# Optimization experiments

Measured on AMD Instinct MI355X. Metric: run time of the kernel, lower is better.

The kernel has to match this reference:

```python
"""One inference step of a hybrid streaming encoder trunk with parallel head groups.

Each layer (pre-norm, adaLN-conditioned, single mixer sub-layer):
  shift, scale, gate = split(c @ w_ada + b_ada)
  h = RMSNorm(x) * (1 + scale) + shift
  [xin, b, cg, z_conv | q, k, v, z_attn] = h @ w_in     (one combined input projection)
  conv head group : a = b * dwconv3_causal(cg * xin) * silu(z_conv)        (D_CONV channels)
  attn head group : o = chunk-band attention (own chunk + 8 previous chunks of CHUNK frames,
                        learned per-head bias on clipped relative distance) * silu(z_attn)
  x = x + gate * (concat[a, o] @ w_out)                  (one output projection)
Final: y = RMSNorm(x) * g_final.

Inputs:
  x_prompt   (BATCH, SEQ, D_MODEL)        first frames of new streams, positions 0..SEQ-1
  x_sample   (DEC_BATCH, DEC_SEQ, D_MODEL) next frames of running streams, positions PAST_LEN..
  cache_k, cache_v (DEPTH, DEC_BATCH, min(512, PAST_LEN), N_HEADS, HEAD_DIM)  newest past K/V rows
  cache_conv (DEPTH, DEC_BATCH, CONV_WIDTH - 1, D_CONV)  last conv-input rows (cg * xin)
  c_prompt (BATCH, D_MODEL), c_sample (DEC_BATCH, D_MODEL)  conditioning vectors
  weights: g_norm (DEPTH, D), w_ada (DEPTH, D, 3D), b_ada (DEPTH, 3D), w_in (DEPTH, D, W_IN_COLS),
           conv_w (DEPTH, CONV_WIDTH, D_CONV), conv_b (DEPTH, D_CONV),
           rel_bias (DEPTH, N_HEADS, 2*MAX_REL+1), w_out (DEPTH, D_MIX, D), g_final (D,)
Returns (y_prompt, y_sample, new_k_prompt, new_v_prompt, new_conv_prompt,
         new_k_sample, new_v_sample, new_conv_sample):
  y_prompt        (BATCH, SEQ, D_MODEL)
  y_sample        (DEC_BATCH, DEC_SEQ, D_MODEL)
  new_k_prompt    (DEPTH, BATCH, min(512, SEQ), N_HEADS, HEAD_DIM)   newest K rows of the prompt
  new_v_prompt    (DEPTH, BATCH, min(512, SEQ), N_HEADS, HEAD_DIM)
  new_conv_prompt (DEPTH, BATCH, CONV_WIDTH - 1, D_CONV)
  new_k_sample    (DEPTH, DEC_BATCH, DEC_SEQ, N_HEADS, HEAD_DIM)     K rows of the new frames
  new_v_sample    (DEPTH, DEC_BATCH, DEC_SEQ, N_HEADS, HEAD_DIM)
  new_conv_sample (DEPTH, DEC_BATCH, CONV_WIDTH - 1, D_CONV)         updated conv buffer
"""
import jax, jax.numpy as jnp
from jax import lax

D_MODEL = 4096
BATCH = 1
SEQ = 16384
DEPTH = 1
DEC_BATCH = 32
DEC_SEQ = 32
PAST_LEN = 1024

CHUNK = 64
N_PAST_CHUNKS = 8
BAND_PAST = N_PAST_CHUNKS * CHUNK
BAND = BAND_PAST + CHUNK
D_MIX = D_MODEL
D_CONV = D_MIX // 2
D_ATTN = D_MIX - D_CONV
HEAD_DIM = 128
N_HEADS = D_ATTN // HEAD_DIM
CONV_WIDTH = 3
MAX_REL = 256
NORM_EPS = 1e-6
ATTN_SCALE = HEAD_DIM ** -0.5
ADA_INIT = 0.2
IN_SPLITS = (D_CONV, 2 * D_CONV, 3 * D_CONV, 4 * D_CONV,
             4 * D_CONV + D_ATTN, 4 * D_CONV + 2 * D_ATTN, 4 * D_CONV + 3 * D_ATTN)
W_IN_COLS = 4 * D_CONV + 4 * D_ATTN


def rmsnorm(x, g):
    xf = x.astype(jnp.float32)
    xf = xf * lax.rsqrt(jnp.mean(xf * xf, axis=-1, keepdims=True) + NORM_EPS)
    return xf.astype(x.dtype) * g


def branch_inputs(x, c, g_norm, w_ada, b_ada, w_in):
    mod = (c @ w_ada + b_ada)[:, None, :]
    shift, scale, gate = jnp.split(mod, 3, axis=-1)
    h = rmsnorm(x, g_norm) * (1 + scale) + shift
    parts = jnp.split(h @ w_in, IN_SPLITS, axis=-1)
    return parts, gate


def depthwise_conv(u_ext, conv_w, conv_b):
    t = u_ext.shape[1] - (CONV_WIDTH - 1)
    out = conv_b
    for i in range(CONV_WIDTH):
        out = out + conv_w[i] * u_ext[:, i:i + t]
    return out


def rel_bias_lookup(rel_bias, rel):
    return rel_bias[:, jnp.clip(rel, -MAX_REL, MAX_REL) + MAX_REL]


def band_attention(q, k, v, bias, mask):
    s = jnp.einsum('bqhd,bkhd->bhqk', q, k).astype(jnp.float32) * ATTN_SCALE + bias.astype(jnp.float32)
    if mask is not None:
        s = jnp.where(mask, s, -jnp.inf)
    p = jax.nn.softmax(s, axis=-1).astype(v.dtype)
    return jnp.einsum('bhqk,bkhd->bqhd', p, v)


def merge(x, a, o, z_conv, z_attn, gate, w_out):
    mixed = jnp.concatenate([a * jax.nn.silu(z_conv), o * jax.nn.silu(z_attn)], axis=-1)
    return x + gate * (mixed @ w_out)


def prompt_layer(x, c, g_norm, w_ada, b_ada, w_in, conv_w, conv_b, rel_bias, w_out):
    bsz, seq, _ = x.shape
    (xin, bg, cg, z_conv, q, k, v, z_attn), gate = branch_inputs(x, c, g_norm, w_ada, b_ada, w_in)
    u = cg * xin
    u_ext = jnp.pad(u, ((0, 0), (CONV_WIDTH - 1, 0), (0, 0)))
    a = bg * depthwise_conv(u_ext, conv_w, conv_b)
    n_chunks = seq // CHUNK
    q, k, v = (t.reshape(bsz, seq, N_HEADS, HEAD_DIM) for t in (q, k, v))
    pad = ((0, 0), (BAND_PAST, 0), (0, 0), (0, 0))
    kp, vp = jnp.pad(k, pad), jnp.pad(v, pad)
    offs = jnp.arange(BAND)
    bias = rel_bias_lookup(rel_bias, jnp.arange(CHUNK)[:, None] + BAND_PAST - offs[None, :])
    q_chunks = jnp.moveaxis(q.reshape(bsz, n_chunks, CHUNK, N_HEADS, HEAD_DIM), 1, 0)

    def one_chunk(args):
        ci, qc = args
        start = ci * CHUNK
        kb = lax.dynamic_slice_in_dim(kp, start, BAND, axis=1)
        vb = lax.dynamic_slice_in_dim(vp, start, BAND, axis=1)
        mask = (start - BAND_PAST + offs >= 0)[None, :]
        return band_attention(qc, kb, vb, bias, mask)

    o = lax.map(one_chunk, (jnp.arange(n_chunks), q_chunks))
    o = jnp.moveaxis(o, 0, 1).reshape(bsz, seq, D_ATTN)
    x_new = merge(x, a, o, z_conv, z_attn, gate, w_out)
    rows = min(BAND_PAST, seq)
    return x_new, k[:, seq - rows:], v[:, seq - rows:], u[:, seq - (CONV_WIDTH - 1):]


def sample_layer(x, c, cache_k, cache_v, cache_conv, g_norm, w_ada, b_ada, w_in, conv_w, conv_b, rel_bias, w_out):
    bsz, t, _ = x.shape
    (xin, bg, cg, z_conv, q, k, v, z_attn), gate = branch_inputs(x, c, g_norm, w_ada, b_ada, w_in)
    u = cg * xin
    u_ext = jnp.concatenate([cache_conv, u], axis=1)
    a = bg * depthwise_conv(u_ext, conv_w, conv_b)
    q, k, v = (z.reshape(bsz, t, N_HEADS, HEAD_DIM) for z in (q, k, v))
    r = cache_k.shape[1]
    kc = jnp.concatenate([cache_k, k], axis=1)
    vc = jnp.concatenate([cache_v, v], axis=1)
    bias = rel_bias_lookup(rel_bias, r + jnp.arange(t)[:, None] - jnp.arange(r + t)[None, :])
    o = band_attention(q, kc, vc, bias, None).reshape(bsz, t, D_ATTN)
    x_new = merge(x, a, o, z_conv, z_attn, gate, w_out)
    return x_new, k, v, u_ext[:, -(CONV_WIDTH - 1):]


def setup_inputs(seed: int = 0) -> dict:
    key = jax.random.key(seed)
    ks = jax.random.split(key, 16)
    f32 = jnp.float32
    r = min(BAND_PAST, PAST_LEN)
    nrm = lambda k, s: jax.random.normal(k, s, f32)
    return {
        'x_prompt': nrm(ks[0], (BATCH, SEQ, D_MODEL)),
        'x_sample': nrm(ks[1], (DEC_BATCH, DEC_SEQ, D_MODEL)),
        'cache_k': nrm(ks[2], (DEPTH, DEC_BATCH, r, N_HEADS, HEAD_DIM)),
        'cache_v': nrm(ks[3], (DEPTH, DEC_BATCH, r, N_HEADS, HEAD_DIM)),
        'cache_conv': nrm(ks[4], (DEPTH, DEC_BATCH, CONV_WIDTH - 1, D_CONV)),
        'c_prompt': nrm(ks[5], (BATCH, D_MODEL)),
        'c_sample': nrm(ks[6], (DEC_BATCH, D_MODEL)),
        'g_norm': 1.0 + 0.01 * nrm(ks[7], (DEPTH, D_MODEL)),
        'w_ada': ADA_INIT * D_MODEL ** -0.5 * nrm(ks[8], (DEPTH, D_MODEL, 3 * D_MODEL)),
        'b_ada': 0.02 * nrm(ks[9], (DEPTH, 3 * D_MODEL)),
        'w_in': D_MODEL ** -0.5 * nrm(ks[10], (DEPTH, D_MODEL, W_IN_COLS)),
        'conv_w': CONV_WIDTH ** -0.5 * nrm(ks[11], (DEPTH, CONV_WIDTH, D_CONV)),
        'conv_b': 0.01 * nrm(ks[12], (DEPTH, D_CONV)),
        'rel_bias': 0.5 * nrm(ks[13], (DEPTH, N_HEADS, 2 * MAX_REL + 1)),
        'w_out': D_MIX ** -0.5 * nrm(ks[14], (DEPTH, D_MIX, D_MODEL)),
        'g_final': 1.0 + 0.01 * nrm(ks[15], (D_MODEL,)),
    }


def reference(x_prompt, x_sample, cache_k, cache_v, cache_conv, c_prompt, c_sample,
              g_norm, w_ada, b_ada, w_in, conv_w, conv_b, rel_bias, w_out, g_final):
    xp, xs = x_prompt, x_sample
    kp_l, vp_l, up_l, ks_l, vs_l, us_l = [], [], [], [], [], []
    for l in range(DEPTH):
        xp, kp, vp, up = prompt_layer(xp, c_prompt, g_norm[l], w_ada[l], b_ada[l], w_in[l],
                                      conv_w[l], conv_b[l], rel_bias[l], w_out[l])
        xs, kn, vn, un = sample_layer(xs, c_sample, cache_k[l], cache_v[l], cache_conv[l],
                                      g_norm[l], w_ada[l], b_ada[l], w_in[l],
                                      conv_w[l], conv_b[l], rel_bias[l], w_out[l])
        kp_l.append(kp); vp_l.append(vp); up_l.append(up)
        ks_l.append(kn); vs_l.append(vn); us_l.append(un)
    y_prompt = rmsnorm(xp, g_final)
    y_sample = rmsnorm(xs, g_final)
    return (y_prompt, y_sample, jnp.stack(kp_l), jnp.stack(vp_l), jnp.stack(up_l),
            jnp.stack(ks_l), jnp.stack(vs_l), jnp.stack(us_l))
```

## Files before the change

kernel.hip:

```cpp
#include <hip/hip_runtime.h>
#include <cstdio>
#include <cstdint>

#ifndef MK_N_LAUNCHES
#define MK_N_LAUNCHES 1
#endif
constexpr int N_LAUNCHES = MK_N_LAUNCHES;
constexpr int PER_PHASE = 6;

constexpr int DM = 4096, MP = 16384, NSB = 32, NST = 32, MS = NSB * NST, MT = MP + MS;
constexpr int LDK = DM + 64;
constexpr int NIN = 16384, DC = 2048, DA = 2048, NH = 16, HD = 128;
constexpr int KPITCH = 576;
constexpr int KROWS = MP + NSB * KPITCH;
constexpr float NORM_EPS = 1e-6f;
constexpr float LOG2E = 1.4426950408889634f;
constexpr float QSCALE = 0.08838834764831845f * LOG2E;
constexpr size_t O_YP = 0, O_YS = (size_t)MP * DM, O_KP = O_YS + (size_t)MS * DM, O_VP = O_KP + 512 * 2048, O_CP = O_VP + 512 * 2048, O_KS = O_CP + 2 * 2048,
                 O_VS = O_KS + (size_t)MS * 2048, O_CS = O_VS + (size_t)MS * 2048, O_END = O_CS + (size_t)NSB * 2 * 2048;
static_assert(O_END == 77729792, "output size");

namespace pg8 {
#define PG8_LAS __attribute__((address_space(3)))
typedef unsigned short bf16_t;
typedef short bf16x8 __attribute__((ext_vector_type(8)));
typedef float f32x4 __attribute__((ext_vector_type(4)));
typedef unsigned u32x4 __attribute__((ext_vector_type(4)));
constexpr int BM = 256, BK = 64, HALF = 128, HTB = HALF * BK * 2  , STAGE_BYTES = 8 * HTB, NXCD = 8, WGM = 8;

__host__ __device__ __forceinline__ int lds_byte(int r, int c) { const int st = (r >> 4) * 2 + (c >> 5), rr = r & 15, cc = c & 31, ob = rr * 64 + cc * 2; return st * 1024 + (ob ^ (((ob >> 9) & 1) << 5)); }
__host__ __device__ __forceinline__ void stage_rc(int b, int& R, int& C) { const int st = b / 1024, sb = b % 1024, swz = sb ^ (((sb >> 9) & 1) << 5); R = (st >> 1) * 16 + swz / 64; C = (st & 1) * 32 + (swz % 64) / 2; }
__host__ __device__ __forceinline__ int perm32(int rho) { const int n = rho >> 4, i = rho & 15; return 8 * (i >> 2) + 4 * n + (i & 3); }

struct Unit { int pm, pn, kb, nt, part; };
struct Gemm { const bf16_t* A; const bf16_t* Bt; int M, N, K, ld;
#if defined(PROBE_GEMM)
    int probe;
#endif
};

struct StaticOrder {
    int nM, nN, nwg, G, c, nK;
#if defined(PROBE_HOT)
    int hot;
#endif
    __host__ __device__ void init(int M, int N, int K, int G_, int c_) { nM = M / BM; nN = N / BM; nK = K / BK; nwg = nM * nN; G = G_; c = c_;
#if defined(PROBE_HOT)
        hot = 0;
#endif
    }
    __host__ __device__ bool next(int i, Unit& u) const {
        const long L = (long)i * G + c; if (L >= nwg) return false;
#if defined(PROBE_HOT)
        if (hot) { const int l = c >> 3; u.pm = l & 7; u.pn = (l >> 3) + PROBE_HOT - 1; return true; }
#endif
        int wgid = (int)L; { const int q = nwg / NXCD, r = nwg % NXCD, xcd = wgid % NXCD, off = wgid / NXCD; wgid = (xcd < r ? xcd * (q + 1) : r * (q + 1) + (xcd - r) * q) + off; }
        const int nig = WGM * nN, gid = wgid / nig, fm = gid * WGM, gsz = (nM - fm) < WGM ? (nM - fm) : WGM;
        u.pm = fm + ((wgid % nig) % gsz); u.pn = (wgid % nig) / gsz; u.kb = 0; u.nt = nK; u.part = -1; return true;
    }
    __device__ __forceinline__ void a_ready(const Unit&) const {}
    __device__ __forceinline__ void done(const Unit&) const {}
};
__device__ __forceinline__ unsigned cvt_pk_bf16(float lo, float hi) { unsigned r; asm volatile("v_cvt_pk_bf16_f32 %0, %1, %2" : "=v"(r) : "v"(lo), "v"(hi)); return r; }
typedef float f32x2 __attribute__((ext_vector_type(2)));
__device__ __forceinline__ float silu_f(float x) { return x * __builtin_amdgcn_rcpf(1.0f + __builtin_amdgcn_exp2f(-1.4426950408889634f * x)); }
__device__ __forceinline__ f32x4 silu4(f32x4 v) { f32x4 r; r[0] = silu_f(v[0]); r[1] = silu_f(v[1]); r[2] = silu_f(v[2]); r[3] = silu_f(v[3]); return r; }
__device__ __forceinline__ u32x4 pack8(f32x4 v0, f32x4 v1) { u32x4 w; w.x = cvt_pk_bf16(v0[0], v0[1]); w.y = cvt_pk_bf16(v0[2], v0[3]); w.z = cvt_pk_bf16(v1[0], v1[1]); w.w = cvt_pk_bf16(v1[2], v1[3]); return w; }
__device__ __forceinline__ int krow_of(int row) { return row < MP ? row : MP + ((row - MP) >> 5) * KPITCH + 512 + (row & 31); }

struct EpiIn {
    static constexpr bool PERM = true, AFTER_DRAIN = false;
    bf16_t *U, *G, *Q, *SZ, *KA, *VA; float* out;
    __device__ __forceinline__ void operator()(const f32x4 (&acc)[2][2][4][2], const Unit& u, int wr, int wc, int fr, int fq) const {
        const int pn = u.pn, row0 = u.pm * BM + wr * 64 + fr;
        if (pn < 32) {
            const int col = (pn & 15) * 128 + wc * 32 + 8 * fq;
            if (pn < 16) {
#pragma unroll
                for (int ai = 0; ai < 2; ++ai)
#pragma unroll
                    for (int m = 0; m < 4; ++m) { const int row = row0 + ai * HALF + m * 16;
                        const f32x4 v0 = acc[ai][0][m][0] * acc[ai][1][m][0], v1 = acc[ai][0][m][1] * acc[ai][1][m][1];
                        *(u32x4*)(U + (size_t)row * DC + col) = pack8(v0, v1);
                        if (u.pm >= 63) { long o = -1;
                            if (row >= MP) { const int t = row & 31; if (t >= 30) o = (long)O_CS + (long)((((row - MP) >> 5) * 2 + (t - 30)) * 2048); }
                            else if (row >= MP - 2) o = (long)O_CP + (long)((row - (MP - 2)) * 2048);
                            if (o >= 0) { *(f32x4*)(out + o + col) = v0; *(f32x4*)(out + o + col + 4) = v1; } } }
            } else {
#pragma unroll
                for (int ai = 0; ai < 2; ++ai)
#pragma unroll
                    for (int m = 0; m < 4; ++m) { const int row = row0 + ai * HALF + m * 16;
                        const f32x4 v0 = acc[ai][0][m][0] * silu4(acc[ai][1][m][0]), v1 = acc[ai][0][m][1] * silu4(acc[ai][1][m][1]);
                        *(u32x4*)(G + (size_t)row * DC + col) = pack8(v0, v1); }
            }
        } else {
            const int part = (pn - 32) >> 3, colp = ((pn - 32) & 7) * 256 + wc * 32 + 8 * fq;
            if (part == 0) {
#pragma unroll
                for (int ai = 0; ai < 2; ++ai)
#pragma unroll
                    for (int m = 0; m < 4; ++m) { const int row = row0 + ai * HALF + m * 16;
#pragma unroll
                        for (int bj = 0; bj < 2; ++bj) *(u32x4*)(Q + (size_t)row * DA + colp + bj * HALF) = pack8(acc[ai][bj][m][0] * QSCALE, acc[ai][bj][m][1] * QSCALE); }
            } else if (part == 3) {
#pragma unroll
                for (int ai = 0; ai < 2; ++ai)
#pragma unroll
                    for (int m = 0; m < 4; ++m) { const int row = row0 + ai * HALF + m * 16;
#pragma unroll
                        for (int bj = 0; bj < 2; ++bj) *(u32x4*)(SZ + (size_t)row * DA + colp + bj * HALF) = pack8(silu4(acc[ai][bj][m][0]), silu4(acc[ai][bj][m][1])); }
            } else {
                bf16_t* dst = part == 1 ? KA : VA;
                float* odp = out + (part == 1 ? O_KP : O_VP); float* ods = out + (part == 1 ? O_KS : O_VS);
#pragma unroll
                for (int ai = 0; ai < 2; ++ai)
#pragma unroll
                    for (int m = 0; m < 4; ++m) { const int row = row0 + ai * HALF + m * 16; const size_t kr = (size_t)krow_of(row);
#pragma unroll
                        for (int bj = 0; bj < 2; ++bj) { *(u32x4*)(dst + kr * DA + colp + bj * HALF) = pack8(acc[ai][bj][m][0], acc[ai][bj][m][1]);
                            if (u.pm >= 62) { float* o = row >= MP ? ods + (size_t)(row - MP) * DA : odp + (size_t)(row - (MP - 512)) * DA;
// ... 307 lines not shown
#pragma unroll
    for (int j = 0; j < 4; ++j) { const int n = (lane >> 3) + 8 * j; const LAS float* s = scr + (8 * c) * 33 + n;
        v4u o; o.x = cvtpk(s[0 * 33], s[1 * 33]); o.y = cvtpk(s[2 * 33], s[3 * 33]); o.z = cvtpk(s[4 * 33], s[5 * 33]); o.w = cvtpk(s[6 * 33], s[7 * 33]);
        *(GAS v4u*)(WT + (size_t)(dst_n0 + n) * LDK + k0 + 8 * c) = o; }
    LDS_WAIT(); asm volatile("" ::: "memory");
}
__device__ __forceinline__ void p0_ada_task(Frame& F, int task) {
    const int n0 = 64 * task, lane = F.lane, w = F.wave, b = lane & 31, kp = lane >> 5;
    LAS float* cs = (LAS float*)(F.lds + RING_OFF + w * 8704);
    f32x16 acc0 = {}, acc1 = {}; float ap0 = 0.f, ap1 = 0.f;
    const float* wbase = F.w_ada + n0 + 2 * b;
    for (int ch = 0; ch < 8; ++ch) {
        const int k0 = 512 * w + 64 * ch;
#pragma unroll
        for (int j = 0; j < 8; ++j) { const int idx = j * 64 + lane, row = idx >> 4, c4 = idx & 15;
            const f32x4 v = *(const f32x4*)(F.c_sample + (size_t)row * DM + k0 + 4 * c4);
            LAS float* d = cs + row * 65 + 4 * c4; d[0] = v[0]; d[1] = v[1]; d[2] = v[2]; d[3] = v[3]; }
        cs[32 * 65 + lane] = F.c_prompt[k0 + lane];
        LDS_WAIT(); asm volatile("" ::: "memory");
#pragma unroll 4
        for (int ks = 0; ks < 32; ++ks) {
            const int k = k0 + 2 * ks + kp;
            const v2u wv = *(const v2u*)(wbase + (size_t)k * (3 * DM));
            const float w0 = __uint_as_float(wv.x), w1 = __uint_as_float(wv.y);
            const float a = cs[b * 65 + 2 * ks + kp], cp = cs[32 * 65 + 2 * ks + kp];
            acc0 = __builtin_amdgcn_mfma_f32_32x32x2f32(a, w0, acc0, 0, 0, 0);
            acc1 = __builtin_amdgcn_mfma_f32_32x32x2f32(a, w1, acc1, 0, 0, 0);
            ap0 = fmaf(cp, w0, ap0); ap1 = fmaf(cp, w1, ap1);
        }
        LDS_WAIT(); asm volatile("" ::: "memory");
    }
    ap0 += __shfl_xor(ap0, 32); ap1 += __shfl_xor(ap1, 32);
#pragma unroll
    for (int i = 0; i < 16; ++i) { const int r = 8 * (i >> 2) + 4 * kp + (i & 3); cs[r * 64 + 2 * b] = acc0[i]; cs[r * 64 + 2 * b + 1] = acc1[i]; }
    if (kp == 0) { cs[32 * 64 + 2 * b] = ap0; cs[32 * 64 + 2 * b + 1] = ap1; }
    LDS_WAIT(); __syncthreads();
    for (int idx = F.tid; idx < 33 * 64; idx += NWAVES * 64) {
        float s = 0.f;
#pragma unroll
        for (int q = 0; q < 8; ++q) s += ((LAS float*)(F.lds + RING_OFF + q * 8704))[idx];
        const int r = idx >> 6, col = n0 + (idx & 63), bb = (r == 32) ? 0 : 1 + r;
        s += F.b_ada[col];
        if (col < DM) F.modB[(size_t)bb * DM + col] = s;
        else if (col < 2 * DM) F.modA[(size_t)bb * DM + col - DM] = F.g_norm[col - DM] * (1.f + s);
        else F.gate[(size_t)bb * DM + col - 2 * DM] = s;
    }
    __syncthreads();
}
__device__ __forceinline__ void p0_prologue(Frame& F) {
    constexpr int N_ADA = 3 * DM / 64;
    for (int t = F.vcu; t < N_ADA; t += F.G) p0_ada_task(F, t);
    LAS float* scr = (LAS float*)(F.lds + RING_OFF + F.wave * 16384);
    const int gw = F.vcu * NWAVES + F.wave, NGW = F.G * NWAVES, lane = F.lane;
    constexpr int I_IN = (DM / 64) * (NIN / 32), I_OUT = (DM / 64) * (DM / 32), I_CACHE = NSB * 512, I_PAD = NSB * 32;
    constexpr int NITEMS = I_IN + I_OUT + 2 * I_CACHE + 2 * I_PAD;
    for (int it = gw; it < NITEMS; it += NGW) {
        int r = it;
        if (r < I_IN) { const int nblk = NIN / 32, kb = r / nblk, nb = r % nblk; p0_transpose_item(F.w_in, DM, NIN, F.WT1, 64 * kb, win_src_col(32 * nb), 32 * nb, scr, lane); continue; } r -= I_IN;
        if (r < I_OUT) { const int nblk = DM / 32, kb = r / nblk, nb = r % nblk; p0_transpose_item(F.w_out, DM, DM, F.WT2, 64 * kb, 32 * nb, 32 * nb, scr, lane); continue; } r -= I_OUT;
        if (r < 2 * I_CACHE) { const int which = r >= I_CACHE; if (which) r -= I_CACHE;
            const float* src = (which ? F.cache_v : F.cache_k) + (size_t)r * 2048; bf16* dst = (which ? F.VA : F.KA) + (size_t)(MP + (r >> 9) * KPITCH + (r & 511)) * 2048;
#pragma unroll
            for (int j = 0; j < 4; ++j) { const f32x4 a = *(const f32x4*)(src + 512 * j + 8 * lane), b = *(const f32x4*)(src + 512 * j + 8 * lane + 4);
                v4u o; o.x = cvtpk(a[0], a[1]); o.y = cvtpk(a[2], a[3]); o.z = cvtpk(b[0], b[1]); o.w = cvtpk(b[2], b[3]); *(GAS v4u*)(dst + 512 * j + 8 * lane) = o; }
            continue; } r -= 2 * I_CACHE;
        { const int which = r >= I_PAD; if (which) r -= I_PAD;
            bf16* dst = (which ? F.VA : F.KA) + (size_t)(MP + (r >> 5) * KPITCH + 544 + (r & 31)) * 2048;
#pragma unroll
            for (int j = 0; j < 4; ++j) *(GAS v4u*)(dst + 512 * j + 8 * lane) = (v4u){0u, 0u, 0u, 0u}; }
    }
}
__device__ __forceinline__ void p1_hrows(Frame& F) {
    const int gw = F.vcu * NWAVES + F.wave, NGW = F.G * NWAVES, lane = F.lane;
    f32x4 A[16], B[16]; int cur_bb = -1;
    for (int m = gw; m < MT; m += NGW) {
        const float* xrow = m < MP ? F.x_prompt + (size_t)m * DM : F.x_sample + (size_t)(m - MP) * DM;
        const int bb = m < MP ? 0 : 1 + ((m - MP) >> 5);
        const GAS f32x4* xr = (const GAS f32x4*)xrow + lane;
        f32x4 v[16];
#pragma unroll
        for (int j = 0; j < 16; ++j) v[j] = xr[64 * j];
        if (bb != cur_bb) { cur_bb = bb;
            const GAS f32x4* ar = (const GAS f32x4*)(F.modA + (size_t)bb * DM) + lane; const GAS f32x4* br = (const GAS f32x4*)(F.modB + (size_t)bb * DM) + lane;
#pragma unroll
            for (int j = 0; j < 16; ++j) { A[j] = ar[64 * j]; B[j] = br[64 * j]; } }
        float s = 0.f;
#pragma unroll
        for (int j = 0; j < 16; ++j) s += (v[j].x * v[j].x + v[j].y * v[j].y) + (v[j].z * v[j].z + v[j].w * v[j].w);
        const float rstd = 1.0f / sqrtf(wave_sum(s) * (1.f / DM) + NORM_EPS);
        GAS v2u* o8 = (GAS v2u*)(F.H + (size_t)m * LDK) + lane;
#pragma unroll
        for (int j = 0; j < 16; ++j) { const f32x4 hv = (v[j] * rstd) * A[j] + B[j]; v2u o; o.x = cvtpk(hv.x, hv.y); o.y = cvtpk(hv.z, hv.w); o8[64 * j] = o; }
    }
}
__device__ __forceinline__ void p5_final(Frame& F, bool splitk) {
    const int gw = F.vcu * NWAVES + F.wave, NGW = F.G * NWAVES, lane = F.lane;
    f32x4 gf[16];
#pragma unroll
    for (int j = 0; j < 8; ++j) { gf[2 * j] = *(const GAS f32x4*)(F.g_final + 512 * j + 8 * lane); gf[2 * j + 1] = *(const GAS f32x4*)(F.g_final + 512 * j + 8 * lane + 4); }
    for (int m = gw; m < MT; m += NGW) {
        f32x4 v[16];
        if (m >= MP && splitk) {
            const float* xr = F.x_sample + (size_t)(m - MP) * DM + 8 * lane; const float* gr = F.gate + (size_t)(1 + ((m - MP) >> 5)) * DM + 8 * lane;
            const float* pr = F.PART + (size_t)(m - MP) * DM + 8 * lane;
#pragma unroll
            for (int j = 0; j < 16; ++j) { const int o = 512 * (j >> 1) + 4 * (j & 1);
                const f32x4 p0 = *(const GAS f32x4*)(pr + o), p1 = *(const GAS f32x4*)(pr + (size_t)MS * DM + o), p2 = *(const GAS f32x4*)(pr + (size_t)2 * MS * DM + o), p3 = *(const GAS f32x4*)(pr + (size_t)3 * MS * DM + o);
                v[j] = *(const GAS f32x4*)(xr + o) + *(const GAS f32x4*)(gr + o) * ((p0 + p1) + (p2 + p3)); }
        } else {
            const bf16* xn = F.XN + (size_t)m * DM + 8 * lane; v4u w[8];
#pragma unroll
            for (int j = 0; j < 8; ++j) w[j] = *(const GAS v4u*)(xn + 512 * j);
#pragma unroll
            for (int j = 0; j < 8; ++j) { v[2 * j] = (f32x4){__uint_as_float(w[j].x << 16), __uint_as_float(w[j].x & 0xffff0000u), __uint_as_float(w[j].y << 16), __uint_as_float(w[j].y & 0xffff0000u)};
                v[2 * j + 1] = (f32x4){__uint_as_float(w[j].z << 16), __uint_as_float(w[j].z & 0xffff0000u), __uint_as_float(w[j].w << 16), __uint_as_float(w[j].w & 0xffff0000u)}; }
        }
        float s = 0.f;
#pragma unroll
        for (int j = 0; j < 16; ++j) s += (v[j].x * v[j].x + v[j].y * v[j].y) + (v[j].z * v[j].z + v[j].w * v[j].w);
        const float rstd = 1.0f / sqrtf(wave_sum(s) * (1.f / DM) + NORM_EPS);
        float* yr = F.out + (size_t)m * DM + 8 * lane;
#pragma unroll
// ... 56 lines not shown
        _Pragma("unroll") for (int r = 0; r < 16; ++r) { const int kk = (r & 3) + 8 * (r >> 2); p0[r] = bp[59 - kk]; p1[r] = bp[27 - kk]; } } \
      if (u.sample && (t) == 8) { _Pragma("unroll") for (int r = 0; r < 16; ++r) p1[r] = -1e30f; } \
      { const bf16* Ks = (const bf16*)((const char*)K_lds + (cur) * SHM_K); \
        _Pragma("unroll") for (int d0 = 0; d0 < 8; ++d0) { const int cb = (d0 * 16 + hi * 8) * 2; \
          const bf16x8 b0 = *(const bf16x8*)((const char*)Ks + KSWZ(r32, cb)), b1 = *(const bf16x8*)((const char*)Ks + KSWZ(32 + r32, cb)); \
          p0 = __builtin_amdgcn_mfma_f32_32x32x16_bf16(b0, qr[d0], p0, 0, 0, 0); \
          p1 = __builtin_amdgcn_mfma_f32_32x32x16_bf16(b1, qr[d0], p1, 0, 0, 0); } } \
      float pmax = p0[0]; \
      _Pragma("unroll") for (int r = 1; r < 16; ++r) pmax = fmaxf(pmax, p0[r]); \
      _Pragma("unroll") for (int r = 0; r < 16; ++r) pmax = fmaxf(pmax, p1[r]); \
      { auto rr = __builtin_amdgcn_permlane32_swap(__float_as_uint(pmax), __float_as_uint(pmax), false, false); pmax = fmaxf(__uint_as_float(rr[0]), __uint_as_float(rr[1])); } \
      float mn, alpha; \
      if (__all(pmax - m_reg <= THRL)) { mn = m_reg; alpha = 1.f; } \
      else { mn = fmaxf(m_reg, pmax); alpha = __builtin_amdgcn_exp2f(m_reg - mn); m_reg = mn; } \
      float ps = 0.f; \
      _Pragma("unroll") for (int r = 0; r < 16; ++r) { p0[r] = __builtin_amdgcn_exp2f(p0[r] - mn); p1[r] = __builtin_amdgcn_exp2f(p1[r] - mn); ps += p0[r] + p1[r]; } \
      { auto rr = __builtin_amdgcn_permlane32_swap(__float_as_uint(ps), __float_as_uint(ps), false, false); ps = __uint_as_float(rr[0]) + __uint_as_float(rr[1]); } \
      if (__any(alpha < 1.f)) { _Pragma("unroll") for (int d = 0; d < 4; ++d) _Pragma("unroll") for (int r = 0; r < 16; ++r) o[d][r] *= alpha; } \
      l_reg = l_reg * alpha + ps; \
      bf16x8 pa0, pa1, pa2, pa3; \
      PK4(p0, 0, pa0); PK4(p0, 8, pa1); PK4(p1, 0, pa2); PK4(p1, 8, pa3); \
      pv_all(o, vb0 + (cur) * SHM_V, pa0, pa1, pa2, pa3); } } while (0)
#define PK4(P, BASE, OUT) do { unsigned a0 = cvtpk(P[BASE + 0], P[BASE + 1]), a1 = cvtpk(P[BASE + 2], P[BASE + 3]);   \
    unsigned b0 = cvtpk(P[BASE + 4], P[BASE + 5]), b1 = cvtpk(P[BASE + 6], P[BASE + 7]);                              \
    auto r0 = __builtin_amdgcn_permlane32_swap(a0, b0, false, false); auto r1 = __builtin_amdgcn_permlane32_swap(a1, b1, false, false); \
    v4u w_ = {r0[0], r1[0], r0[1], r1[1]}; OUT = *reinterpret_cast<bf16x8*>(&w_); } while (0)
#define STEP(t, cur) do { WGBAR(); const bool more_ = (t) + 1 < u.T && !(u.probe & 2); if (more_) SLOAD(x, (t) + 1); COMPUTE(t, cur); if (more_) SWRITE((cur) ^ 1, x); } while (0)
  for (int t = u.t0; t < u.T; t += 2) { STEP(t, 0); if (t + 1 < u.T) STEP(t + 1, 1); }
#undef STEP
#undef PK4
#undef COMPUTE
#undef WGBAR
#undef SLOAD
#undef SWRITE
  if (wact && !(u.probe & 4)) {
    const float rl = __builtin_amdgcn_rcpf(l_reg); const int orow = qrow + r32;
    const bf16* szr = F.SZ + (size_t)orow * DA + u.h * HD + 4 * hi; bf16* mr = F.MIX + (size_t)orow * LDK + DC + u.h * HD + 4 * hi;
    v2u sz[16];
#pragma unroll
    for (int d0 = 0; d0 < 4; ++d0)
#pragma unroll
      for (int g = 0; g < 4; ++g) sz[d0 * 4 + g] = *(const GAS v2u*)(szr + d0 * 32 + g * 8);
#pragma unroll
    for (int d0 = 0; d0 < 4; ++d0)
#pragma unroll
      for (int g = 0; g < 4; ++g) { const v2u z = sz[d0 * 4 + g];
        const float v0 = o[d0][4 * g + 0] * rl * __uint_as_float(z.x << 16), v1 = o[d0][4 * g + 1] * rl * __uint_as_float(z.x & 0xffff0000u);
        const float v2 = o[d0][4 * g + 2] * rl * __uint_as_float(z.y << 16), v3 = o[d0][4 * g + 3] * rl * __uint_as_float(z.y & 0xffff0000u);
        v2u w; w.x = cvtpk(v0, v1); w.y = cvtpk(v2, v3); *(GAS v2u*)(mr + d0 * 32 + g * 8) = w; }
  }
  __syncthreads();
}
}
__device__ __forceinline__ void p3_attention(Frame& F, char* lds, int probe) {
  for (int u = F.vcu; u < NH * (MP / 256); u += F.G) { const int h = u >> 6, qb = u & 63; const int t0 = 8 - 4 * qb > 0 ? 8 - 4 * qb : 0;
    att::attn_unit(F, lds, att::AUnit{h, 256 * qb, 256 * qb - 512, t0, 12, 0, probe}); }
  for (int u = F.vcu; u < NSB * NH; u += F.G) { const int b = u >> 4, h = u & 15;
    att::attn_unit(F, lds, att::AUnit{h, MP + 32 * b, MP + b * KPITCH, 0, 9, 1, probe}); }
}
__device__ __forceinline__ void unpack8(const v4u w, float (&f)[8]) {
  f[0] = __uint_as_float(w.x << 16); f[1] = __uint_as_float(w.x & 0xffff0000u); f[2] = __uint_as_float(w.y << 16); f[3] = __uint_as_float(w.y & 0xffff0000u);
  f[4] = __uint_as_float(w.z << 16); f[5] = __uint_as_float(w.z & 0xffff0000u); f[6] = __uint_as_float(w.w << 16); f[7] = __uint_as_float(w.w & 0xffff0000u); }
__device__ __forceinline__ void p3_convmix(Frame& F) {
  const int gw = F.vcu * NWAVES + F.wave, NGW = F.G * NWAVES, lane = F.lane;
  constexpr int RB = 34; static_assert(MT % RB == 0 && (MT / RB) * 4 == 2048, "conv items");
  for (int it = gw; it < (MT / RB) * 4; it += NGW) {
    const int rb = it >> 2, c = 512 * (it & 3) + 8 * lane, r0 = RB * rb;
    float w0[8], w1[8], w2[8], cb[8], um2[8], um1[8];
    { const f32x4 a0 = *(const GAS f32x4*)(F.conv_w + c), a1 = *(const GAS f32x4*)(F.conv_w + c + 4), b0 = *(const GAS f32x4*)(F.conv_w + DC + c), b1 = *(const GAS f32x4*)(F.conv_w + DC + c + 4);
      const f32x4 c0 = *(const GAS f32x4*)(F.conv_w + 2 * DC + c), c1 = *(const GAS f32x4*)(F.conv_w + 2 * DC + c + 4), d0 = *(const GAS f32x4*)(F.conv_b + c), d1 = *(const GAS f32x4*)(F.conv_b + c + 4);
#pragma unroll
      for (int j = 0; j < 4; ++j) { w0[j] = a0[j]; w0[4 + j] = a1[j]; w1[j] = b0[j]; w1[4 + j] = b1[j]; w2[j] = c0[j]; w2[4 + j] = c1[j]; cb[j] = d0[j]; cb[4 + j] = d1[j]; } }
    if (r0 == 0) {
#pragma unroll
      for (int j = 0; j < 8; ++j) { um2[j] = 0.f; um1[j] = 0.f; } }
    else if (r0 > MP && ((r0 - MP) & 31) == 1) { const float* cc = F.cache_conv + (size_t)((r0 - MP) >> 5) * 2 * DC + DC + c;
#pragma unroll
      for (int j = 0; j < 8; ++j) um2[j] = cc[j];
      unpack8(*(const GAS v4u*)(F.U + (size_t)(r0 - 1) * DC + c), um1); }
    else if (r0 >= MP && ((r0 - MP) & 31) == 0) {
#pragma unroll
      for (int j = 0; j < 8; ++j) { um2[j] = 0.f; um1[j] = 0.f; } }
    else { unpack8(*(const GAS v4u*)(F.U + (size_t)(r0 - 2) * DC + c), um2); unpack8(*(const GAS v4u*)(F.U + (size_t)(r0 - 1) * DC + c), um1); }
    for (int g0 = 0; g0 < RB; g0 += 8) {
      const int nr = RB - g0 < 8 ? RB - g0 : 8;
      v4u ur[8], gr[8];
#pragma unroll
      for (int i = 0; i < 8; ++i) if (i < nr) { const size_t ro = (size_t)(r0 + g0 + i) * DC + c; ur[i] = *(const GAS v4u*)(F.U + ro); gr[i] = *(const GAS v4u*)(F.Gc + ro); }
#pragma unroll
      for (int i = 0; i < 8; ++i) if (i < nr) { const int r = r0 + g0 + i; float uu[8], gg[8], ov[8];
        if (r >= MP && ((r - MP) & 31) == 0) { const float* cc = F.cache_conv + (size_t)((r - MP) >> 5) * 2 * DC + c;
#pragma unroll
          for (int j = 0; j < 8; ++j) { um2[j] = cc[j]; um1[j] = cc[DC + j]; } }
        unpack8(ur[i], uu); unpack8(gr[i], gg);
#pragma unroll
        for (int j = 0; j < 8; ++j) { ov[j] = (cb[j] + w0[j] * um2[j] + w1[j] * um1[j] + w2[j] * uu[j]) * gg[j]; um2[j] = um1[j]; um1[j] = uu[j]; }
        v4u o; o.x = cvtpk(ov[0], ov[1]); o.y = cvtpk(ov[2], ov[3]); o.z = cvtpk(ov[4], ov[5]); o.w = cvtpk(ov[6], ov[7]);
        *(GAS v4u*)(F.MIX + (size_t)r * LDK + c) = o; }
    }
  }
}
struct Args { const float* in[16]; float* out; unsigned char* ws; int ph_lo, ph_hi; };
__global__ void __launch_bounds__(NWAVES * 64, 2) fwd(Args args) {
    extern __shared__ __attribute__((aligned(16))) unsigned char lds[];
    Frame F;
    F.lds = (LAS unsigned char*)lds;
    F.MISC = (volatile LAS unsigned*)(F.lds + MISC_OFF);
    F.tid = threadIdx.x; F.lane = F.tid & 63; F.wave = __builtin_amdgcn_readfirstlane(F.tid >> 6);
    F.G = gridDim.x; { const int bx = blockIdx.x; F.vcu = (F.G % 8 == 0) ? (bx % 8) * (F.G / 8) + bx / 8 : bx; }
    unsigned char* ws = args.ws;
    F.ctl = (gu32*)(ws + WS_CTL);
    F.x_prompt = args.in[0]; F.x_sample = args.in[1]; F.cache_k = args.in[2]; F.cache_v = args.in[3]; F.cache_conv = args.in[4]; F.c_prompt = args.in[5]; F.c_sample = args.in[6];
    F.g_norm = args.in[7]; F.w_ada = args.in[8]; F.b_ada = args.in[9]; F.w_in = args.in[10]; F.conv_w = args.in[11]; F.conv_b = args.in[12]; F.rel_bias = args.in[13]; F.w_out = args.in[14]; F.g_final = args.in[15];
    F.out = args.out;
    F.modA = (float*)(ws + WS_MOD); F.modB = (float*)(ws + WS_MOD + MOD_STRIDE); F.gate = (float*)(ws + WS_MOD + 2 * MOD_STRIDE);
    F.WT1 = (bf16*)(ws + WS_WT1); F.WT2 = (bf16*)(ws + WS_WT2); F.H = (bf16*)(ws + WS_H); F.MIX = (bf16*)(ws + WS_H);
    F.U = (bf16*)(ws + WS_U); F.Gc = (bf16*)(ws + WS_G); F.Q = (bf16*)(ws + WS_Q); F.SZ = (bf16*)(ws + WS_SZ); F.KA = (bf16*)(ws + WS_KA); F.VA = (bf16*)(ws + WS_VA); F.XN = (bf16*)(ws + WS_XN); F.PART = (float*)(ws + WS_PART);
    for (int u = F.tid; u < (LDS_BYTES - LDSCTL_OFF) / 4; u += NWAVES * 64) ((LAS unsigned*)(F.lds + LDSCTL_OFF))[u] = 0u;
    __syncthreads();
    XcdBarrier bar; bar.bar = (unsigned*)(F.ctl + CW_BAR); bar.x = 0; bar.st = nullptr;
    if (N_LAUNCHES != PER_PHASE) bar = xcd_barrier_post((unsigned*)(F.ctl + CW_BAR), F.MISC + 8);
#define GRID_BAR() do { if (N_LAUNCHES != PER_PHASE) xcd_barrier(bar); } while (0)
    const int lo = args.ph_lo, hi = args.ph_hi;
    const bool splitk = (F.G == 256);
#define IN(k) (lo <= (k) && (k) < hi)
#define BOTH(k) (IN(k) && IN((k) + 1))
#ifndef PROBE_REPEAT
#define PROBE_REPEAT 0
#endif
#define REP(k) ((PROBE_REPEAT >> (4 * (k))) & 15)
    if (IN(0)) { for (int rep = 0; rep <= REP(0); ++rep) { p0_prologue(F); if (BOTH(0)) GRID_BAR(); } }
    if (IN(1)) { for (int rep = 0; rep <= REP(1); ++rep) { p1_hrows(F); if (BOTH(1)) GRID_BAR(); } }
    for (int rep = 0; rep <= REP(2); ++rep)
    if (IN(2)) {
        pg8::Gemm g{F.H, F.WT1, MT, NIN, DM, LDK}; pg8::StaticOrder S; S.init(MT, NIN, DM, F.G, (int)blockIdx.x);
#if defined(PROBE_GEMM)
        g.probe = rep ? PROBE_GEMM : 0;
#endif
#if defined(PROBE_HOT)
        S.hot = rep;
#endif
        pg8::EpiIn E{F.U, F.Gc, F.Q, F.SZ, F.KA, F.VA, F.out};
        pg8::gemm_phase<pg8::EpiIn, pg8::StaticOrder, PG8_ALIGN, PG8_SP2>(F.lds + RING_OFF, g, S, E);
        if (BOTH(2)) GRID_BAR();
    }
    for (int rep = 0; rep <= REP(3); ++rep)
    if (IN(3)) {
#if defined(PROBE_P3) && PROBE_P3 == 1
        if (rep == 0) p3_convmix(F); p3_attention(F, (char*)lds + RING_OFF, rep ? PROBE_ATT : 0);
#elif defined(PROBE_P3) && PROBE_P3 == 2
        if (rep == 0) p3_attention(F, (char*)lds + RING_OFF, 0); p3_convmix(F);
#else
        p3_attention(F, (char*)lds + RING_OFF, 0); p3_convmix(F);
#endif
        if (BOTH(3)) GRID_BAR(); }
    for (int rep = 0; rep <= REP(4); ++rep)
    if (IN(4)) {
        pg8::Gemm g{F.MIX, F.WT2, MT, DM, DM, LDK};
#if defined(PROBE_GEMM)
        g.probe = 0;
#endif
        pg8::EpiOut E{F.x_prompt, F.x_sample, F.gate, F.XN, F.PART};
        if (splitk) { pg8::TailSplitOrder S; S.init(F.G, (int)blockIdx.x); pg8::gemm_phase<pg8::EpiOut, pg8::TailSplitOrder, PG8_ALIGN, PG8_SP2>(F.lds + RING_OFF, g, S, E); }
        else { pg8::StaticOrder S; S.init(MT, DM, DM, F.G, (int)blockIdx.x); pg8::gemm_phase<pg8::EpiOut, pg8::StaticOrder, PG8_ALIGN, PG8_SP2>(F.lds + RING_OFF, g, S, E); }
        if (BOTH(4)) GRID_BAR();
    }
    if (IN(5)) { p5_final(F, splitk); }
#undef IN
#undef BOTH
}

extern "C" void kernel_launch(void* const* d_in, const int* in_sizes, int n_in, void* d_out, int out_size, void* d_ws, size_t ws_size, hipStream_t stream) {
    static int grid = 0;
    if (grid == 0) {
        if (n_in != 16 || in_sizes[0] != MP * DM || out_size != (int)O_END || ws_size < WS_END) {
            fprintf(stderr, "kernel_launch: shape mismatch: n_in %d in0 %d out %d ws %zu (need >= %zu); nothing launched\n", n_in, n_in > 0 ? in_sizes[0] : -1, out_size, ws_size, (size_t)WS_END); grid = -1; return; }
        int dev = 0, cus = 0, per_cu = 0;
        if (hipGetDevice(&dev) != hipSuccess || hipDeviceGetAttribute(&cus, hipDeviceAttributeMultiprocessorCount, dev) != hipSuccess) { fprintf(stderr, "kernel_launch: device query failed\n"); grid = -1; return; }
        if (hipFuncSetAttribute((const void*)fwd, hipFuncAttributeMaxDynamicSharedMemorySize, LDS_BYTES) != hipSuccess) { fprintf(stderr, "kernel_launch: hipFuncSetAttribute failed\n"); grid = -1; return; }
        if (hipOccupancyMaxActiveBlocksPerMultiprocessor(&per_cu, (const void*)fwd, NWAVES * 64, LDS_BYTES) != hipSuccess || per_cu < 1)
            fprintf(stderr, "kernel_launch: note: occupancy query reports %d workgroups per CU\n", per_cu);
        (void)hipGetLastError();
        grid = cus;
    }
    if (grid < 0) return;
// ... 13 lines not shown
```

Measured before the change: 2.980 ms.

## Read past K/V cache directly in a dedicated sample-attention routine

The prologue no longer converts the fp32 K/V cache into padded bf16 rows of the KA/VA buffers, and the K-row pitch collapses to a plain row index. A new sample_pairs routine handles two (batch, head) pairs per workgroup. It loads the fp32 cache rows straight from global memory, converts them in registers into LDS, and splits the 512 past keys across four waves. Their partial softmax states are then merged through LDS. This removes a prologue pass and the padded-buffer traffic, at the cost of a more complex merge step and fp32 loads inside attention. An MFMA probe under an ifdef is also added.

```diff
diff --git a/kernel.hip b/kernel.hip
--- a/kernel.hip
+++ b/kernel.hip
@@ -11,8 +11,7 @@
 constexpr int DM = 4096, MP = 16384, NSB = 32, NST = 32, MS = NSB * NST, MT = MP + MS;
 constexpr int LDK = DM + 64;
 constexpr int NIN = 16384, DC = 2048, DA = 2048, NH = 16, HD = 128;
-constexpr int KPITCH = 576;
-constexpr int KROWS = MP + NSB * KPITCH;
+constexpr int KROWS = MT;
 constexpr float NORM_EPS = 1e-6f;
 constexpr float LOG2E = 1.4426950408889634f;
 constexpr float QSCALE = 0.08838834764831845f * LOG2E;
@@ -66,7 +65,7 @@
 __device__ __forceinline__ float silu_f(float x) { return x * __builtin_amdgcn_rcpf(1.0f + __builtin_amdgcn_exp2f(-1.4426950408889634f * x)); }
 __device__ __forceinline__ f32x4 silu4(f32x4 v) { f32x4 r; r[0] = silu_f(v[0]); r[1] = silu_f(v[1]); r[2] = silu_f(v[2]); r[3] = silu_f(v[3]); return r; }
 __device__ __forceinline__ u32x4 pack8(f32x4 v0, f32x4 v1) { u32x4 w; w.x = cvt_pk_bf16(v0[0], v0[1]); w.y = cvt_pk_bf16(v0[2], v0[3]); w.z = cvt_pk_bf16(v1[0], v1[1]); w.w = cvt_pk_bf16(v1[2], v1[3]); return w; }
-__device__ __forceinline__ int krow_of(int row) { return row < MP ? row : MP + ((row - MP) >> 5) * KPITCH + 512 + (row & 31); }
+__device__ __forceinline__ int krow_of(int row) { return row; }
 
 struct EpiIn {
     static constexpr bool PERM = true, AFTER_DRAIN = false;
@@ -480,22 +479,12 @@
     for (int t = F.vcu; t < N_ADA; t += F.G) p0_ada_task(F, t);
     LAS float* scr = (LAS float*)(F.lds + RING_OFF + F.wave * 16384);
     const int gw = F.vcu * NWAVES + F.wave, NGW = F.G * NWAVES, lane = F.lane;
-    constexpr int I_IN = (DM / 64) * (NIN / 32), I_OUT = (DM / 64) * (DM / 32), I_CACHE = NSB * 512, I_PAD = NSB * 32;
-    constexpr int NITEMS = I_IN + I_OUT + 2 * I_CACHE + 2 * I_PAD;
+    constexpr int I_IN = (DM / 64) * (NIN / 32), I_OUT = (DM / 64) * (DM / 32);
+    constexpr int NITEMS = I_IN + I_OUT;
     for (int it = gw; it < NITEMS; it += NGW) {
         int r = it;
         if (r < I_IN) { const int nblk = NIN / 32, kb = r / nblk, nb = r % nblk; p0_transpose_item(F.w_in, DM, NIN, F.WT1, 64 * kb, win_src_col(32 * nb), 32 * nb, scr, lane); continue; } r -= I_IN;
-        if (r < I_OUT) { const int nblk = DM / 32, kb = r / nblk, nb = r % nblk; p0_transpose_item(F.w_out, DM, DM, F.WT2, 64 * kb, 32 * nb, 32 * nb, scr, lane); continue; } r -= I_OUT;
-        if (r < 2 * I_CACHE) { const int which = r >= I_CACHE; if (which) r -= I_CACHE;
-            const float* src = (which ? F.cache_v : F.cache_k) + (size_t)r * 2048; bf16* dst = (which ? F.VA : F.KA) + (size_t)(MP + (r >> 9) * KPITCH + (r & 511)) * 2048;
-#pragma unroll
-            for (int j = 0; j < 4; ++j) { const f32x4 a = *(const f32x4*)(src + 512 * j + 8 * lane), b = *(const f32x4*)(src + 512 * j + 8 * lane + 4);
-                v4u o; o.x = cvtpk(a[0], a[1]); o.y = cvtpk(a[2], a[3]); o.z = cvtpk(b[0], b[1]); o.w = cvtpk(b[2], b[3]); *(GAS v4u*)(dst + 512 * j + 8 * lane) = o; }
-            continue; } r -= 2 * I_CACHE;
-        { const int which = r >= I_PAD; if (which) r -= I_PAD;
-            bf16* dst = (which ? F.VA : F.KA) + (size_t)(MP + (r >> 5) * KPITCH + 544 + (r & 31)) * 2048;
-#pragma unroll
-            for (int j = 0; j < 4; ++j) *(GAS v4u*)(dst + 512 * j + 8 * lane) = (v4u){0u, 0u, 0u, 0u}; }
+        { const int nblk = DM / 32, kb = r / nblk, nb = r % nblk; p0_transpose_item(F.w_out, DM, DM, F.WT2, 64 * kb, 32 * nb, 32 * nb, scr, lane); }
     }
 }
 __device__ __forceinline__ void p1_hrows(Frame& F) {
@@ -658,11 +647,139 @@
   __syncthreads();
 }
 }
+namespace att {
+constexpr int SOFF_ML = RING_BYTES + 1024, SOFF_BT = SOFF_ML + 8 * 256;
+static_assert(SOFF_BT + 2 * 2560 <= LDS_BYTES && SOFF_ML >= MISC_OFF + 128, "sample attention LDS map");
+__device__ __forceinline__ void sample_pairs(Frame& F, char* lds, int wg) {
+  const int tid = F.tid, wid = F.wave, lane = F.lane, r32 = lane & 31, hi = lane >> 5, q4 = wid & 3, pr = wid >> 2;
+  const int pair = 2 * wg + pr, b = pair >> 4, h = pair & 15;
+  char* wreg = lds + wid * 16384;
+  float* btab = (float*)(lds + SOFF_BT + pr * 2560);
+  float* ml = (float*)(lds + SOFF_ML);
+  { const int t4 = tid & 255; const int hh = (2 * wg + (tid >> 8)) & 15; float* bt = (float*)(lds + SOFF_BT + (tid >> 8) * 2560);
+    for (int i = t4; i < 640; i += 256) { const int bi = i + 192 < 512 ? i + 192 : 512; bt[i] = F.rel_bias[hh * 513 + bi] * LOG2E; } }
+  bf16x8 qr[8];
+  { const bf16* Qw = F.Q + (size_t)(MP + 32 * b + r32) * DA + h * HD + hi * 8;
+#pragma unroll
+    for (int d0 = 0; d0 < 8; ++d0) qr[d0] = *(const bf16x8*)(Qw + d0 * 16); }
+  float m_reg = -1e30f, l_reg = 0.f; f32x16 o[4] = {};
+  const int vb = (int)(uintptr_t)(wreg + 8192) + v_rd_base(lane);
+  __syncthreads();
+  const int nsub = q4 == 3 ? 5 : 4;
+  int kwf[4], kwb[2];
+#pragma unroll
+  for (int j = 0; j < 4; ++j) kwf[j] = hi * 256 + ((8 * r32) ^ (((2 * j + hi) & 7) << 4));
+#pragma unroll
+  for (int j = 0; j < 2; ++j) kwb[j] = (lane >> 4) * 256 + ((16 * (lane & 15)) ^ (((4 * j + (lane >> 4)) & 7) << 4));
+  const int vwf = hi * 64 + ((4 * r32) >> 5) * 512 + ((4 * r32) & 31) * 2, vwb = (lane >> 4) * 64 + ((8 * (lane & 15)) >> 5) * 512 + ((8 * (lane & 15)) & 31) * 2;
+  const unsigned lofs = (unsigned)(hi * (NH * HD) + 4 * r32) * 4u;
+  const unsigned lofb = (unsigned)((lane >> 4) * DA + 8 * (lane & 15)) * 2u;
+  for (int s = 0; s < nsub; ++s) {
+    const int jbase = s < 4 ? 128 * q4 + 32 * s : 512;
+    if (s < 4) { const char* kg = (const char*)(F.cache_k + ((size_t)(b * 512 + jbase) * NH + h) * HD);
+#pragma unroll
+      for (int hf = 0; hf < 2; ++hf) { f32x4 kv[8];
+#pragma unroll
+        for (int i = 0; i < 8; ++i) kv[i] = *(const GAS f32x4*)(kg + (size_t)(8 * hf + i) * (2 * NH * HD * 4) + lofs);
+#pragma unroll
+        for (int i = 0; i < 8; ++i) { v2u w; w.x = cvtpk(kv[i][0], kv[i][1]); w.y = cvtpk(kv[i][2], kv[i][3]); *(v2u*)(wreg + kwf[i & 3] + (8 * hf + i) * 512) = w; } } }
+    else { const char* kg = (const char*)(F.KA + (size_t)(MP + 32 * b) * DA + h * HD); v4u kv[8];
+#pragma unroll
+      for (int i = 0; i < 8; ++i) kv[i] = *(const GAS v4u*)(kg + (size_t)i * (4 * DA * 2) + lofb);
+#pragma unroll
+      for (int i = 0; i < 8; ++i) *(v4u*)(wreg + kwb[i & 1] + i * 1024) = kv[i]; }
+    asm volatile("s_waitcnt lgkmcnt(0)" ::: "memory");
+    f32x16 p0;
+    { const float* bp = btab + (549 + r32 - 4 * hi - jbase);
+#pragma unroll
+      for (int r = 0; r < 16; ++r) { const int kk = (r & 3) + 8 * (r >> 2); p0[r] = bp[27 - kk]; } }
+#pragma unroll
+    for (int d0 = 0; d0 < 8; ++d0) { const bf16x8 kf = *(const bf16x8*)(wreg + KSWZ(r32, (d0 * 16 + hi * 8) * 2)); p0 = __builtin_amdgcn_mfma_f32_32x32x16_bf16(kf, qr[d0], p0, 0, 0, 0); }
+    float pmax = p0[0];
+#pragma unroll
+    for (int r = 1; r < 16; ++r) pmax = fmaxf(pmax, p0[r]);
+    { auto rr = __builtin_amdgcn_permlane32_swap(__float_as_uint(pmax), __float_as_uint(pmax), false, false); pmax = fmaxf(__uint_as_float(rr[0]), __uint_as_float(rr[1])); }
+    float mn, alpha;
+    if (__all(pmax - m_reg <= THRL)) { mn = m_reg; alpha = 1.f; }
+    else { mn = fmaxf(m_reg, pmax); alpha = __builtin_amdgcn_exp2f(m_reg - mn); m_reg = mn; }
+    float ps = 0.f;
+#pragma unroll
+    for (int r = 0; r < 16; ++r) { p0[r] = __builtin_amdgcn_exp2f(p0[r] - mn); ps += p0[r]; }
+    { auto rr = __builtin_amdgcn_permlane32_swap(__float_as_uint(ps), __float_as_uint(ps), false, false); ps = __uint_as_float(rr[0]) + __uint_as_float(rr[1]); }
+    if (__any(alpha < 1.f)) {
+#pragma unroll
+      for (int d = 0; d < 4; ++d)
+#pragma unroll
+        for (int r = 0; r < 16; ++r) o[d][r] *= alpha; }
+    l_reg = l_reg * alpha + ps;
+    bf16x8 pa0, pa1;
+#define PK4(P, BASE, OUT) do { unsigned a0 = cvtpk(P[BASE + 0], P[BASE + 1]), a1 = cvtpk(P[BASE + 2], P[BASE + 3]);   \
+    unsigned b0 = cvtpk(P[BASE + 4], P[BASE + 5]), b1 = cvtpk(P[BASE + 6], P[BASE + 7]);                              \
+    auto r0 = __builtin_amdgcn_permlane32_swap(a0, b0, false, false); auto r1 = __builtin_amdgcn_permlane32_swap(a1, b1, false, false); \
+    v4u w_ = {r0[0], r1[0], r0[1], r1[1]}; OUT = *reinterpret_cast<bf16x8*>(&w_); } while (0)
+    PK4(p0, 0, pa0); PK4(p0, 8, pa1);
+#undef PK4
+    if (s < 4) { const char* vg = (const char*)(F.cache_v + ((size_t)(b * 512 + jbase) * NH + h) * HD);
+#pragma unroll
+      for (int hf = 0; hf < 2; ++hf) { f32x4 vv[8];
+#pragma unroll
+        for (int i = 0; i < 8; ++i) vv[i] = *(const GAS f32x4*)(vg + (size_t)(8 * hf + i) * (2 * NH * HD * 4) + lofs);
+#pragma unroll
+        for (int i = 0; i < 8; ++i) { v2u w; w.x = cvtpk(vv[i][0], vv[i][1]); w.y = cvtpk(vv[i][2], vv[i][3]);
+          *(v2u*)(wreg + 8192 + vwf + hf * 4096 + ((i >> 1) & 1) * 2048 + ((i >> 2) & 1) * 256 + (i & 1) * 128) = w; } } }
+    else { const char* vg = (const char*)(F.VA + (size_t)(MP + 32 * b) * DA + h * HD); v4u vn[8];
+#pragma unroll
+      for (int i = 0; i < 8; ++i) vn[i] = *(const GAS v4u*)(vg + (size_t)i * (4 * DA * 2) + lofb);
+#pragma unroll
+      for (int i = 0; i < 8; ++i) *(v4u*)(wreg + 8192 + vwb + ((i >> 2) & 1) * 4096 + (i & 1) * 2048 + ((i >> 1) & 1) * 256) = vn[i]; }
+    asm volatile("s_waitcnt lgkmcnt(0)" ::: "memory");
+#define PK(L, H) (bf16x8){L[0], L[1], L[2], L[3], H[0], H[1], H[2], H[3]}
+#define PVB(D0) do { const s16x4 l0 = tr_read<v_rd_off(D0, 0, 0)>(vb), h0 = tr_read<v_rd_off(D0, 0, 1)>(vb), l1 = tr_read<v_rd_off(D0, 1, 0)>(vb), h1 = tr_read<v_rd_off(D0, 1, 1)>(vb); \
+      asm volatile("s_waitcnt lgkmcnt(0)" ::: "memory"); SBAR(); \
+      o[D0] = __builtin_amdgcn_mfma_f32_32x32x16_bf16(PK(l0, h0), pa0, o[D0], 0, 0, 0); o[D0] = __builtin_amdgcn_mfma_f32_32x32x16_bf16(PK(l1, h1), pa1, o[D0], 0, 0, 0); } while (0)
+    PVB(0); PVB(1); PVB(2); PVB(3);
+#undef PVB
+#undef PK
+    asm volatile("s_waitcnt lgkmcnt(0)" ::: "memory");
+  }
+#pragma unroll
+  for (int d0 = 0; d0 < 4; ++d0)
+#pragma unroll
+    for (int g = 0; g < 4; ++g) *(f32x4*)(wreg + d0 * 4096 + lane * 64 + g * 16) = (f32x4){o[d0][4 * g], o[d0][4 * g + 1], o[d0][4 * g + 2], o[d0][4 * g + 3]};
+  if (hi == 0) { ml[wid * 64 + r32] = m_reg; ml[wid * 64 + 32 + r32] = l_reg; }
+  asm volatile("s_waitcnt lgkmcnt(0)" ::: "memory"); __syncthreads();
+  { float mj[4], lj[4], M = -1e30f;
+#pragma unroll
+    for (int j = 0; j < 4; ++j) { mj[j] = ml[(4 * pr + j) * 64 + r32]; lj[j] = ml[(4 * pr + j) * 64 + 32 + r32]; M = fmaxf(M, mj[j]); }
+    float L = 0.f, wj[4];
+#pragma unroll
+    for (int j = 0; j < 4; ++j) { wj[j] = __builtin_amdgcn_exp2f(mj[j] - M); L += wj[j] * lj[j]; }
+    const float rl = __builtin_amdgcn_rcpf(L);
+    f32x4 acc[4];
+#pragma unroll
+    for (int g = 0; g < 4; ++g) acc[g] = (f32x4){0.f, 0.f, 0.f, 0.f};
+#pragma unroll
+    for (int j = 0; j < 4; ++j) { const char* pj = lds + (4 * pr + j) * 16384 + q4 * 4096 + lane * 64;
+#pragma unroll
+      for (int g = 0; g < 4; ++g) acc[g] += *(const f32x4*)(pj + g * 16) * wj[j]; }
+    const int orow = MP + 32 * b + r32;
+    const bf16* szr = F.SZ + (size_t)orow * DA + h * HD + 32 * q4 + 4 * hi; bf16* mr = F.MIX + (size_t)orow * LDK + DC + h * HD + 32 * q4 + 4 * hi;
+    v2u sz[4];
+#pragma unroll
+    for (int g = 0; g < 4; ++g) sz[g] = *(const GAS v2u*)(szr + g * 8);
+#pragma unroll
+    for (int g = 0; g < 4; ++g) { const v2u z = sz[g];
+      const float v0 = acc[g][0] * rl * __uint_as_float(z.x << 16), v1 = acc[g][1] * rl * __uint_as_float(z.x & 0xffff0000u);
+      const float v2 = acc[g][2] * rl * __uint_as_float(z.y << 16), v3 = acc[g][3] * rl * __uint_as_float(z.y & 0xffff0000u);
+      v2u w; w.x = cvtpk(v0, v1); w.y = cvtpk(v2, v3); *(GAS v2u*)(mr + g * 8) = w; }
+  }
+  __syncthreads();
+}
+}
 __device__ __forceinline__ void p3_attention(Frame& F, char* lds, int probe) {
   for (int u = F.vcu; u < NH * (MP / 256); u += F.G) { const int h = u >> 6, qb = u & 63; const int t0 = 8 - 4 * qb > 0 ? 8 - 4 * qb : 0;
     att::attn_unit(F, lds, att::AUnit{h, 256 * qb, 256 * qb - 512, t0, 12, 0, probe}); }
-  for (int u = F.vcu; u < NSB * NH; u += F.G) { const int b = u >> 4, h = u & 15;
-    att::attn_unit(F, lds, att::AUnit{h, MP + 32 * b, MP + b * KPITCH, 0, 9, 1, probe}); }
+  if (!(probe & 8)) for (int wg = F.vcu; wg < NSB * NH / 2; wg += F.G) att::sample_pairs(F, lds, wg);
 }
 __device__ __forceinline__ void unpack8(const v4u w, float (&f)[8]) {
   f[0] = __uint_as_float(w.x << 16); f[1] = __uint_as_float(w.x & 0xffff0000u); f[2] = __uint_as_float(w.y << 16); f[3] = __uint_as_float(w.y & 0xffff0000u);
@@ -737,6 +854,26 @@
 #define REP(k) ((PROBE_REPEAT >> (4 * (k))) & 15)
     if (IN(0)) { for (int rep = 0; rep <= REP(0); ++rep) { p0_prologue(F); if (BOTH(0)) GRID_BAR(); } }
     if (IN(1)) { for (int rep = 0; rep <= REP(1); ++rep) { p1_hrows(F); if (BOTH(1)) GRID_BAR(); } }
+#if defined(PROBE_MFMA)
+    if (IN(2)) {
+        const bf16* ha = F.H + (size_t)(blockIdx.x * 64 + F.lane) * LDK + F.wave * 64; const bf16* wb = F.WT1 + (size_t)(blockIdx.x * 64 + F.lane) * LDK + F.wave * 64;
+        bf16x8 a[8], b[8];
+#pragma unroll
+        for (int j = 0; j < 8; ++j) { a[j] = *(const bf16x8*)(ha + 8 * j); b[j] = *(const bf16x8*)(wb + 8 * j); }
+        f32x4 acc[16];
+#pragma unroll
+        for (int j = 0; j < 16; ++j) acc[j] = (f32x4){0.f, 0.f, 0.f, 0.f};
+        for (int it = 0; it < 17 * 64 * 4 / PROBE_MFMA; ++it) {
+#pragma unroll
+            for (int j = 0; j < 16; ++j) acc[j] = __builtin_amdgcn_mfma_f32_16x16x32_bf16(a[j & 7], b[(j >> 1) & 7], acc[j], 0, 0, 0);
+        }
+        float sacc = 0.f;
+#pragma unroll
+        for (int j = 0; j < 16; ++j) sacc += acc[j][0] + acc[j][1] + acc[j][2] + acc[j][3];
+        if (sacc == 12345.678f) F.ctl[64] = 1u;
+        GRID_BAR();
+    }
+#endif
     for (int rep = 0; rep <= REP(2); ++rep)
     if (IN(2)) {
         pg8::Gemm g{F.H, F.WT1, MT, NIN, DM, LDK}; pg8::StaticOrder S; S.init(MT, NIN, DM, F.G, (int)blockIdx.x);
```

Result: faster. 2.907 ms (-2.5%).
